# Performance work log

Measured on AMD Instinct MI355X. Metric: run time of the kernel, lower is better.

Reference implementation:

```python
import jax
import jax.numpy as jnp
from jax import lax
import numpy as np

D_MODEL = 1024
BATCH = 8
SEQ = 4096
DEPTH = 4

D_A = D_MODEL // 2
A_HEAD_DIM = 128
A_HEADS = D_A // A_HEAD_DIM
A_CHUNK = 64
D_B = D_MODEL // 4
B_BLOCKS = 4
B_BLOCK_DIM = D_B // B_BLOCKS
CONV_WIDTH = 4
LRU_C = 8.0
D_C = D_MODEL // 4
C_GROUPS = 4
C_GROUP_DIM = D_C // C_GROUPS
C_CHUNK = 128

D_MIX = D_A + D_B + D_C
SPLIT_SIZES = (D_A, D_A, D_A, D_A, D_B, D_B, D_C, D_C)
D_IN = sum(SPLIT_SIZES)
D_FF = ((8 * D_MODEL // 3 + 127) // 128) * 128
EPS = 1e-6


def rmsnorm(x, gain):
    x32 = x.astype(jnp.float32)
    y = x32 * lax.rsqrt(jnp.mean(x32 * x32, axis=-1, keepdims=True) + EPS)
    return (y * gain.astype(jnp.float32)).astype(x.dtype)


def group_rmsnorm(x, gain, n_groups):
    shp = x.shape
    x32 = x.astype(jnp.float32).reshape(shp[:-1] + (n_groups, shp[-1] // n_groups))
    y = x32 * lax.rsqrt(jnp.mean(x32 * x32, axis=-1, keepdims=True) + EPS)
    return y.reshape(shp) * gain.astype(jnp.float32)


def swiglu(x, w_gate, w_up, w_down):
    return (jax.nn.silu(x @ w_gate) * (x @ w_up)) @ w_down


def hgrn2(q, f_logit, i, g, lower_bound, norm_gain):
    bsz, seq, _ = q.shape
    n_chunks = seq // A_CHUNK
    f32 = jnp.float32
    q = jax.nn.silu(q.astype(f32))
    lb = lower_bound.astype(f32)
    forget = lb + (1.0 - lb) * jax.nn.sigmoid(f_logit.astype(f32))
    k = 1.0 - forget
    log_f = jnp.log(forget)

    def to_chunks(t):
        return t.reshape(bsz, n_chunks, A_CHUNK, A_HEADS, A_HEAD_DIM).transpose(1, 0, 3, 2, 4)

    qc, kc, vc = to_chunks(q), to_chunks(k), to_chunks(i.astype(f32))
    bc = jnp.cumsum(to_chunks(log_f), axis=3)
    causal = jnp.tril(jnp.ones((A_CHUNK, A_CHUNK), bool))[:, :, None]

    def chunk_step(state, inp):
        q_t, k_t, v_t, b_t = inp
        diff = jnp.where(causal, b_t[:, :, :, None, :] - b_t[:, :, None, :, :], -jnp.inf)
        scores = jnp.einsum('bhtk,bhtsk,bhsk->bhts', q_t, jnp.exp(diff), k_t)
        out = (jnp.einsum('bhts,bhsv->bhtv', scores, v_t)
               + jnp.einsum('bhtk,bhkv->bhtv', q_t * jnp.exp(b_t), state))
        b_end = b_t[:, :, -1:, :]
        state = (jnp.exp(b_end[:, :, 0, :, None]) * state
                 + jnp.einsum('bhsk,bhsv->bhkv', k_t * jnp.exp(b_end - b_t), v_t))
        return state, out

    state0 = jnp.zeros((bsz, A_HEADS, A_HEAD_DIM, A_HEAD_DIM), f32)
    _, o = lax.scan(chunk_step, state0, (qc, kc, vc, bc))
    o = o.transpose(1, 0, 3, 2, 4).reshape(bsz, seq, D_A)
    o = group_rmsnorm(o, norm_gain, A_HEADS) * jax.nn.silu(g.astype(f32))
    return o.astype(g.dtype)


def rglru(xb, gate, conv_w, conv_b, w_a, b_a, w_x, b_x, lam, norm_gain):
    bsz, seq, _ = xb.shape
    f32 = jnp.float32
    xp = jnp.pad(xb, ((0, 0), (CONV_WIDTH - 1, 0), (0, 0)))
    xc = conv_b + xp[:, 0:seq] * conv_w[0]
    for tap in range(1, CONV_WIDTH):
        xc = xc + xp[:, tap:tap + seq] * conv_w[tap]
    xh = xc.reshape(bsz, seq, B_BLOCKS, B_BLOCK_DIM)
    r = jax.nn.sigmoid((jnp.einsum('blhi,hij->blhj', xh, w_a) + b_a).astype(f32)).reshape(bsz, seq, D_B)
    gate_in = jax.nn.sigmoid((jnp.einsum('blhi,hij->blhj', xh, w_x) + b_x).astype(f32)).reshape(bsz, seq, D_B)
    log_a = -LRU_C * r * jax.nn.softplus(-lam.astype(f32))
    a = jnp.exp(log_a)
    mult = jnp.sqrt(-jnp.expm1(2.0 * log_a))
    u = mult * gate_in * xc.astype(f32)

    def combine(left, right):
        return right[0] * left[0], right[0] * left[1] + right[1]

    _, h = lax.associative_scan(combine, (a, u), axis=1)
    y = h * jax.nn.gelu(gate.astype(f32))
    return group_rmsnorm(y, norm_gain, B_BLOCKS).astype(xb.dtype)


def chunked_sgu(u_in, v_in, w_s, b_s, norm_gain):
    bsz, seq, _ = u_in.shape
    n_chunks = seq // C_CHUNK
    f32 = jnp.float32
    u = jax.nn.gelu(u_in.astype(f32))
    v = jax.nn.gelu(v_in.astype(f32)).reshape(bsz, n_chunks, C_CHUNK, C_GROUPS, C_GROUP_DIM)
    mu = jnp.mean(v, axis=-1, keepdims=True)
    var = jnp.mean(jnp.square(v - mu), axis=-1, keepdims=True)
    v = (v - mu) * lax.rsqrt(var + EPS)
    w = w_s.astype(f32) * jnp.tril(jnp.ones((C_CHUNK, C_CHUNK), f32))
    z = jnp.einsum('gts,bnsgc->bntgc', w, v) + b_s.astype(f32).T[:, :, None]
    y = u * z.reshape(bsz, seq, D_C)
    return group_rmsnorm(y, norm_gain, C_GROUPS).astype(u_in.dtype)


def setup_inputs(seed: int = 0) -> dict:
    key = jax.random.key(seed)
    ks = jax.random.split(key, 32)
    f32 = jnp.float32

    def nrm(k, shape, scale):
        return jax.random.normal(k, shape, f32) * scale

    def gain(k, shape):
        return 1.0 + 0.05 * jax.random.normal(k, shape, f32)

    a0 = jax.random.uniform(ks[15], (DEPTH, D_B), f32, 0.9, 0.999)
    lam = jnp.log(a0) - jnp.log1p(-a0)
    return {
        'x': jax.random.normal(ks[0], (BATCH, SEQ, D_MODEL), f32),
        'ffn1_norm': gain(ks[1], (DEPTH, D_MODEL)),
        'ffn1_wg': nrm(ks[2], (DEPTH, D_MODEL, D_FF), D_MODEL ** -0.5),
        'ffn1_wu': nrm(ks[3], (DEPTH, D_MODEL, D_FF), D_MODEL ** -0.5),
        'ffn1_wd': nrm(ks[4], (DEPTH, D_FF, D_MODEL), D_FF ** -0.5),
        'mix_norm': gain(ks[5], (DEPTH, D_MODEL)),
        'w_in': nrm(ks[6], (DEPTH, D_MODEL, D_IN), D_MODEL ** -0.5),
        'hgrn_lb_logits': nrm(ks[7], (DEPTH, D_A), 0.5),
        'hgrn_norm': gain(ks[8], (DEPTH, D_A)),
        'conv_w': nrm(ks[9], (DEPTH, CONV_WIDTH, D_B), CONV_WIDTH ** -0.5),
        'conv_b': nrm(ks[10], (DEPTH, D_B), 0.02),
        'lru_wa': nrm(ks[11], (DEPTH, B_BLOCKS, B_BLOCK_DIM, B_BLOCK_DIM), B_BLOCK_DIM ** -0.5),
        'lru_ba': nrm(ks[12], (DEPTH, B_BLOCKS, B_BLOCK_DIM), 0.02),
        'lru_wx': nrm(ks[13], (DEPTH, B_BLOCKS, B_BLOCK_DIM, B_BLOCK_DIM), B_BLOCK_DIM ** -0.5),
        'lru_bx': nrm(ks[14], (DEPTH, B_BLOCKS, B_BLOCK_DIM), 0.02),
        'lru_lambda': lam,
        'lru_norm': gain(ks[16], (DEPTH, D_B)),
        'sgu_w': nrm(ks[17], (DEPTH, C_GROUPS, C_CHUNK, C_CHUNK), C_CHUNK ** -0.5),
        'sgu_b': gain(ks[18], (DEPTH, C_GROUPS, C_CHUNK)),
        'sgu_norm': gain(ks[19], (DEPTH, D_C)),
        'w_out': nrm(ks[20], (DEPTH, D_MIX, D_MODEL), D_MIX ** -0.5),
        'ffn2_norm': gain(ks[21], (DEPTH, D_MODEL)),
        'ffn2_wg': nrm(ks[22], (DEPTH, D_MODEL, D_FF), D_MODEL ** -0.5),
        'ffn2_wu': nrm(ks[23], (DEPTH, D_MODEL, D_FF), D_MODEL ** -0.5),
        'ffn2_wd': nrm(ks[24], (DEPTH, D_FF, D_MODEL), D_FF ** -0.5),
        'final_norm': gain(ks[25], (D_MODEL,)),
    }


def reference(x, ffn1_norm, ffn1_wg, ffn1_wu, ffn1_wd, mix_norm, w_in, hgrn_lb_logits, hgrn_norm,
              conv_w, conv_b, lru_wa, lru_ba, lru_wx, lru_bx, lru_lambda, lru_norm,
              sgu_w, sgu_b, sgu_norm, w_out, ffn2_norm, ffn2_wg, ffn2_wu, ffn2_wd, final_norm):
    lb_soft = jax.nn.softmax(hgrn_lb_logits.astype(jnp.float32), axis=0)
    lower_bounds = jnp.cumsum(lb_soft, axis=0) - lb_soft[0]
    split_points = [int(p) for p in np.cumsum(SPLIT_SIZES)[:-1]]
    h = x
    for layer in range(DEPTH):
        h = h + 0.5 * swiglu(rmsnorm(h, ffn1_norm[layer]), ffn1_wg[layer], ffn1_wu[layer], ffn1_wd[layer])
        z = rmsnorm(h, mix_norm[layer]) @ w_in[layer]
        q, f_logit, i, g, xb, gate, u, v = jnp.split(z, split_points, axis=-1)
        out_a = hgrn2(q, f_logit, i, g, lower_bounds[layer], hgrn_norm[layer])
        out_b = rglru(xb, gate, conv_w[layer], conv_b[layer], lru_wa[layer], lru_ba[layer],
                      lru_wx[layer], lru_bx[layer], lru_lambda[layer], lru_norm[layer])
        out_c = chunked_sgu(u, v, sgu_w[layer], sgu_b[layer], sgu_norm[layer])
        h = h + jnp.concatenate([out_a, out_b, out_c], axis=-1) @ w_out[layer]
        h = h + 0.5 * swiglu(rmsnorm(h, ffn2_norm[layer]), ffn2_wg[layer], ffn2_wu[layer], ffn2_wd[layer])
    return rmsnorm(h, final_norm)
```

## Files before the change

kernel.hip:

```cpp
#include <hip/hip_runtime.h>
#include <hip/hip_cooperative_groups.h>
#include <cstdio>
#include <cstdint>
namespace cg = cooperative_groups;
namespace pg8 {
#define PG8_LAS __attribute__((address_space(3)))
typedef unsigned short bf16_t;
typedef short bf16x8 __attribute__((ext_vector_type(8)));
typedef float f32x4 __attribute__((ext_vector_type(4)));
typedef unsigned u32x4 __attribute__((ext_vector_type(4)));
constexpr int BM = 256, BK = 64, HALF = 128, HTB = HALF * BK * 2  , STAGE_BYTES = 8 * HTB, NXCD = 8, WGM = 8;

__host__ __device__ __forceinline__ int lds_byte(int r, int c) { const int st = (r >> 4) * 2 + (c >> 5), rr = r & 15, cc = c & 31, ob = rr * 64 + cc * 2; return st * 1024 + (ob ^ (((ob >> 9) & 1) << 5)); }
__host__ __device__ __forceinline__ void stage_rc(int b, int& R, int& C) { const int st = b / 1024, sb = b % 1024, swz = sb ^ (((sb >> 9) & 1) << 5); R = (st >> 1) * 16 + swz / 64; C = (st & 1) * 32 + (swz % 64) / 2; }
__host__ __device__ __forceinline__ int perm32(int rho) { const int n = rho >> 4, i = rho & 15; return 8 * (i >> 2) + 4 * n + (i & 3); }

struct Unit { int pm, pn; };
struct Gemm { const bf16_t* A; const bf16_t* Bt; int M, N, K; };

struct StaticOrder {
    int nM, nN, nwg, G, c;
    __host__ __device__ void init(int M, int N, int G_, int c_) { nM = M / BM; nN = N / BM; nwg = nM * nN; G = G_; c = c_; }
    __host__ __device__ bool next(int i, Unit& u) const {
        const long L = (long)i * G + c; if (L >= nwg) return false;
// ... 145 lines not shown
            PG8_BAR; PG8_WAIT_L(0); PG8_MMA(1, 0, At, B0); PG8_BAR; PG8_SCHED;
            PG8_STAGE(PG8_SB(1, 1), b3 + hstep, voffB);
            PG8_WAIT_V(6); PG8_BAR; PG8_MMA(1, 1, At, B1); PG8_BAR;
            }
        }
        if constexpr (ALIGN_EPI) { if (wr == 0) PG8_BAR; }
        if constexpr (!Epi::AFTER_DRAIN) { E(acc, cur, wr, wc, fr, fq); S.done(cur); }
        if (!has_next) break;
#pragma unroll
        for (int a = 0; a < 2; ++a)
#pragma unroll
            for (int b = 0; b < 2; ++b)
#pragma unroll
                for (int m = 0; m < 4; ++m)
#pragma unroll
                    for (int n = 0; n < 2; ++n) acc[a][b][m][n] = (f32x4){0.f, 0.f, 0.f, 0.f};
        cur = nxt; cA = nA; cB = nB; ++ui;
        if constexpr (ALIGN_EPI) { if (wr == 1) PG8_BAR; }
    }
    PG8_WAIT_V(0);
    if constexpr (!ALIGN_EPI) { if (wr == 0) PG8_BAR; }
    PG8_BAR;
    if constexpr (Epi::AFTER_DRAIN) { E.fused(acc, cur, wr, wc, fr, fq, lds, wid, lane); S.done(cur); }
#undef PG8_SA
#undef PG8_SB
#undef PG8_STAGE
#undef PG8_LDA
#undef PG8_LDB
#undef PG8_MMA
#undef PG8_WAIT_V
#undef PG8_WAIT_L
#undef PG8_BAR
#undef PG8_SCHED
}
}

#define LAS __attribute__((address_space(3)))
typedef unsigned short bf16;
typedef short bf16x8 __attribute__((ext_vector_type(8)));
typedef float f32x4 __attribute__((ext_vector_type(4)));
typedef unsigned u32x4 __attribute__((ext_vector_type(4)));
typedef unsigned u32x2 __attribute__((ext_vector_type(2)));
using pg8::cvt_pk_bf16;
using pg8::fsigmoid;

#ifndef HG_SCALE
#define HG_SCALE 1.0f
#endif
#ifndef LR_SCALE
#define LR_SCALE 1.0f
#endif
#ifndef SG_SCALE
#define SG_SCALE 1.0f
#endif
#ifndef GEMM_MASK
#define GEMM_MASK 0
#endif
constexpr int NWAVES = 8, NTHREADS = 512;
constexpr int DEPTH = 4, BATCH = 8, SEQ = 4096, D = 1024, T = BATCH * SEQ, FF = 2816, DIN = 3072;
constexpr float EPS = 1e-6f;
constexpr int LDS_BYTES = 147456;
constexpr int ZQ = 0, ZF = 512, ZI = 1024, ZG = 1536, ZX = 2048, ZGATE = 2304, ZU = 2560, ZV = 2816;
constexpr size_t MiB = 1u << 20;
constexpr size_t W_GU = (size_t)2 * FF * D * 2, W_D = (size_t)D * FF * 2, W_IN = (size_t)DIN * D * 2, W_OUT = (size_t)D * D * 2;
constexpr size_t OFF_GU1 = 0, OFF_D1 = OFF_GU1 + W_GU, OFF_IN = OFF_D1 + W_D, OFF_OUT = OFF_IN + W_IN, OFF_GU2 = OFF_OUT + W_OUT, OFF_D2 = OFF_GU2 + W_GU, W_LAYER = OFF_D2 + W_D;
constexpr size_t WS_W = 1 * MiB, WS_XN = WS_W + DEPTH * W_LAYER, WS_Z = WS_XN + (size_t)T * D * 2, WS_HS = WS_Z + (size_t)T * DIN * 2, WS_HD = WS_HS + (size_t)256 * 65536, WS_LE = WS_HD + 256 * 512, WS_LH = WS_LE + 256 * 512, WS_LP = WS_LH + (size_t)T * 256 * 4, WS_END = WS_LP + (size_t)T * 256 * 4;

struct Args { const float* in[26]; float* out; unsigned char* ws; };
typedef const Args __attribute__((address_space(4))) CArgs;
enum { I_X = 0, I_F1N, I_F1G, I_F1U, I_F1D, I_MIXN, I_WIN, I_LB, I_HN, I_CW, I_CB, I_WA, I_BA, I_WX, I_BX, I_LAM, I_LN, I_SW, I_SB, I_SN, I_WOUT, I_F2N, I_F2G, I_F2U, I_F2D, I_FN };

__device__ __forceinline__ float bf2f(unsigned short h) { return __uint_as_float((unsigned)h << 16); }
__device__ __forceinline__ unsigned short f2bf(float f) { return (unsigned short)(cvt_pk_bf16(f, 0.f) & 0xffffu); }
__device__ __forceinline__ float gelu_t(float x) { return x * fsigmoid(1.5957691216f * (x + 0.044715f * x * x * x)); }
__device__ __forceinline__ float silu_f(float x) { return x * fsigmoid(x); }
__device__ __forceinline__ float wave_sum(float v) {
#pragma unroll
    for (int o = 1; o < 64; o <<= 1) v += __shfl_xor(v, o);
    return v;
}
#define BLOCK_SYNC() do { asm volatile("s_waitcnt lgkmcnt(0)" ::: "memory"); __builtin_amdgcn_s_barrier(); asm volatile("" ::: "memory"); } while (0)
__device__ __forceinline__ int opaque_tid() { int t = threadIdx.x; asm volatile("" : "+v"(t)); return t; }

__device__ __forceinline__ void transpose_item(const float* W, int K, int N, bf16* WT, int k0, int n0, int drow0, LAS float* scr, int lane) {
#pragma unroll 8
    for (int i = 0; i < 32; ++i) { const int kk = 2 * i + (lane >> 5); scr[kk * 33 + (lane & 31)] = W[(size_t)(k0 + kk) * N + n0 + (lane & 31)]; }
    asm volatile("s_waitcnt lgkmcnt(0)" ::: "memory");
    const int c = lane & 7;
#pragma unroll
    for (int j = 0; j < 4; ++j) { const int n = (lane >> 3) + 8 * j; const LAS float* s = scr + (8 * c) * 33 + n;
        u32x4 o; o.x = cvt_pk_bf16(s[0 * 33], s[1 * 33]); o.y = cvt_pk_bf16(s[2 * 33], s[3 * 33]); o.z = cvt_pk_bf16(s[4 * 33], s[5 * 33]); o.w = cvt_pk_bf16(s[6 * 33], s[7 * 33]);
        *(u32x4*)(WT + (size_t)(drow0 + n) * K + k0 + 8 * c) = o; }
    asm volatile("s_waitcnt lgkmcnt(0)" ::: "memory");
}
__device__ __forceinline__ void convert_weights(CArgs& a, LAS unsigned char* lds, int gw, int NGW, int wave, int lane) {
    LAS float* scr = (LAS float*)(lds + wave * 16384);
    constexpr int I_FFU = (D / 64) * (FF / 32), I_FFD = (FF / 64) * (D / 32), I_IN_ = (D / 64) * (DIN / 32), I_OUT_ = (D / 64) * (D / 32);
    constexpr int PER_LAYER = 4 * I_FFU + 2 * I_FFD + I_IN_ + I_OUT_;
    for (int it = gw; it < DEPTH * PER_LAYER; it += NGW) {
        const int layer = it / PER_LAYER; int r = it % PER_LAYER;
        bf16* wl = (bf16*)(a.ws + WS_W + (size_t)layer * W_LAYER);
        const float* src; int K, N; bf16* dst; int mode = 0;
        if (r < I_FFU) { src = a.in[I_F1G] + (size_t)layer * D * FF; K = D; N = FF; dst = wl + OFF_GU1 / 2; mode = 1; }
        else if ((r -= I_FFU) < I_FFU) { src = a.in[I_F1U] + (size_t)layer * D * FF; K = D; N = FF; dst = wl + OFF_GU1 / 2; mode = 2; }
        else if ((r -= I_FFU) < I_FFD) { src = a.in[I_F1D] + (size_t)layer * D * FF; K = FF; N = D; dst = wl + OFF_D1 / 2; }
        else if ((r -= I_FFD) < I_IN_) { src = a.in[I_WIN] + (size_t)layer * D * DIN; K = D; N = DIN; dst = wl + OFF_IN / 2; }
        else if ((r -= I_IN_) < I_OUT_) { src = a.in[I_WOUT] + (size_t)layer * D * D; K = D; N = D; dst = wl + OFF_OUT / 2; }
        else if ((r -= I_OUT_) < I_FFU) { src = a.in[I_F2G] + (size_t)layer * D * FF; K = D; N = FF; dst = wl + OFF_GU2 / 2; mode = 1; }
        else if ((r -= I_FFU) < I_FFU) { src = a.in[I_F2U] + (size_t)layer * D * FF; K = D; N = FF; dst = wl + OFF_GU2 / 2; mode = 2; }
        else { r -= I_FFU; src = a.in[I_F2D] + (size_t)layer * D * FF; K = FF; N = D; dst = wl + OFF_D2 / 2; }
        const int nblk = N / 32, kb = r / nblk, nb = r % nblk, n0 = 32 * nb;
        const int drow0 = mode == 0 ? n0 : ((n0 >> 7) * 256 + (n0 & 127) + (mode == 2 ? 128 : 0));
        transpose_item(src, K, N, dst, 64 * kb, n0, drow0, scr, lane);
    }
}
template <bool FINAL>
__device__ __forceinline__ void norm_rows(const float* src, const bf16* y, float ys, float* hdst, const float* gain, bf16* xn, float* fout, int gw, int NGW, int lane) {
    f32x4 gv[4];
#pragma unroll
    for (int j = 0; j < 4; ++j) gv[j] = ((const f32x4*)gain)[lane + 64 * j];
    for (int m0 = gw; m0 < T; m0 += 2 * NGW) {
        f32x4 v[2][4]; u32x2 yw[2][4];
#pragma unroll
        for (int r = 0; r < 2; ++r) { const int m = m0 + r * NGW; const f32x4* xr = (const f32x4*)(src + (size_t)m * D) + lane;
#pragma unroll
            for (int j = 0; j < 4; ++j) v[r][j] = xr[64 * j];
            if (y) { const u32x2* yr = (const u32x2*)(y + (size_t)m * D) + lane;
#pragma unroll
                for (int j = 0; j < 4; ++j) yw[r][j] = yr[64 * j]; } }
        float s[2];
#pragma unroll
        for (int r = 0; r < 2; ++r) { s[r] = 0.f;
            if (y) {
#pragma unroll
                for (int j = 0; j < 4; ++j) { const u32x2 w = yw[r][j];
                    v[r][j].x += ys * __uint_as_float(w.x << 16); v[r][j].y += ys * __uint_as_float(w.x & 0xffff0000u); v[r][j].z += ys * __uint_as_float(w.y << 16); v[r][j].w += ys * __uint_as_float(w.y & 0xffff0000u); } }
#pragma unroll
            for (int j = 0; j < 4; ++j) s[r] += (v[r][j].x * v[r][j].x + v[r][j].y * v[r][j].y) + (v[r][j].z * v[r][j].z + v[r][j].w * v[r][j].w); }
#pragma unroll
        for (int o = 1; o < 64; o <<= 1) { s[0] += __shfl_xor(s[0], o); s[1] += __shfl_xor(s[1], o); }
#pragma unroll
        for (int r = 0; r < 2; ++r) { const int m = m0 + r * NGW; const float rstd = rsqrtf(s[r] * (1.f / D) + EPS);
            if (!FINAL && hdst) { f32x4* hr = (f32x4*)(hdst + (size_t)m * D) + lane;
#pragma unroll
                for (int j = 0; j < 4; ++j) hr[64 * j] = v[r][j]; }
            if (FINAL) { f32x4* o = (f32x4*)(fout + (size_t)m * D) + lane;
#pragma unroll
                for (int j = 0; j < 4; ++j) o[64 * j] = v[r][j] * rstd * gv[j];
            } else { u32x2* o = (u32x2*)(xn + (size_t)m * D) + lane;
#pragma unroll
                for (int j = 0; j < 4; ++j) { const f32x4 q = v[r][j] * rstd * gv[j]; u32x2 w; w.x = cvt_pk_bf16(q.x, q.y); w.y = cvt_pk_bf16(q.z, q.w); o[64 * j] = w; } } }
    }
}

template <int KSTEPS>
__device__ __forceinline__ f32x4 mma16(const LAS bf16* A, int lda, const LAS bf16* B, int ldb, f32x4 acc, int fr, int fq) {
    const LAS bf16* ap = A + fr * lda + fq * 8; const LAS bf16* bp = B + fr * ldb + fq * 8;
#pragma unroll
    for (int kk = 0; kk < KSTEPS; ++kk) {
        const bf16x8 av = *(const LAS bf16x8*)(ap + kk * 32); const bf16x8 bv = *(const LAS bf16x8*)(bp + kk * 32);
        acc = __builtin_amdgcn_mfma_f32_16x16x32_bf16(bv, av, acc, 0, 0, 0);
    }
    return acc;
}

constexpr int QLD = 136, SLD = 72;
constexpr int NSEG = 8, SEG_CHUNKS = SEQ / 64 / NSEG;
template <bool FULL>
__device__ __forceinline__ void hgrn_seg(CArgs& a, LAS unsigned char* lds, int layer, int item, const bf16* z, bf16* mix, float* HS, float* HD) {
    const int tid = opaque_tid(), lane = tid & 63, wave = tid >> 6, fr = lane & 15, fq = lane >> 4;
    const int b = item >> 5, hd = (item >> 3) & 3, sgi = item & 7;
    LAS bf16* Q = (LAS bf16*)(lds);
    LAS bf16* Kt = (LAS bf16*)(lds + 17408);
    LAS bf16* KsT = (LAS bf16*)(lds + 34816);
    LAS bf16* VT = (LAS bf16*)(lds + 53248);
    LAS bf16* S = (LAS bf16*)(lds + 71680);
    LAS bf16* StT = (LAS bf16*)(lds + 80896);
    LAS float* dk = (LAS float*)(lds + 115712);
    LAS float* seg = (LAS float*)(lds + 116224);
    LAS float* red = (LAS float*)(lds + 118272);
    const int ch = tid & 127, tq = tid >> 7;
    float lb;
    { const float* lg = a.in[I_LB] + hd * 128 + ch; const float l0 = lg[0], l1 = lg[512], l2 = lg[1024], l3 = lg[1536];
      const float mx = fmaxf(fmaxf(l0, l1), fmaxf(l2, l3)); const float e0 = __expf(l0 - mx), e1 = __expf(l1 - mx), e2 = __expf(l2 - mx), e3 = __expf(l3 - mx);
      const float inv = 1.f / (e0 + e1 + e2 + e3); lb = (layer >= 1 ? e1 : 0.f) + (layer >= 2 ? e2 : 0.f) + (layer >= 3 ? e3 : 0.f); lb *= inv; }
    const float oml = 1.f - lb;
    f32x4 st[8];
#pragma unroll
    for (int i = 0; i < 8; ++i) st[i] = (f32x4){0.f, 0.f, 0.f, 0.f};
    if (FULL) {
        for (int j = 0; j < sgi; ++j) { const float* Sj = HS + (size_t)(item - sgi + j) * 16384 + (16 * wave + fr) * 128 + 4 * fq; const float* Dj = HD + (item - sgi + j) * 128 + 4 * fq;
#pragma unroll
            for (int kb = 0; kb < 8; ++kb) st[kb] = st[kb] * *(const f32x4*)(Dj + 16 * kb) + *(const f32x4*)(Sj + 16 * kb); }
#pragma unroll
        for (int kb = 0; kb < 8; ++kb) { u32x2 w; w.x = cvt_pk_bf16(st[kb][0], st[kb][1]); w.y = cvt_pk_bf16(st[kb][2], st[kb][3]);
            *(LAS u32x2*)(StT + (16 * wave + fr) * QLD + 16 * kb + 4 * fq) = w; }
    }
    const int tb = wave & 3, vh = wave >> 2;
    const float* gn = a.in[I_HN] + layer * 512 + hd * 128;
    float dsum = 1.f;
    f32x4 ggv[4];
    if (FULL) {
#pragma unroll
        for (int i = 0; i < 4; ++i) ggv[i] = *(const f32x4*)(gn + 16 * ((wave >> 2) * 4 + i) + 4 * fq); }
    unsigned short rf[16], rq[16], ri[16];
    const size_t tseg = (size_t)b * SEQ + (size_t)sgi * SEG_CHUNKS * 64;
    { const bf16* zr = z + (tseg + tq * 16) * DIN + hd * 128 + ch;
#pragma unroll
      for (int j = 0; j < 16; ++j) { rf[j] = zr[(size_t)j * DIN + ZF]; ri[j] = zr[(size_t)j * DIN + ZI]; if (FULL) rq[j] = zr[(size_t)j * DIN + ZQ]; } }
    BLOCK_SYNC();
    for (int c = 0; c < SEG_CHUNKS; ++c) {
        const size_t t0 = tseg + c * 64;
        float bl[16], kv[16]; float run = 1.f;
#pragma unroll
        for (int j = 0; j < 16; ++j) { const float x = fminf(fmaxf(bf2f(rf[j]), -30.f), 30.f); const float e = __expf(-x), sg = __builtin_amdgcn_rcpf(1.f + e);
            const float f = lb + oml * sg; run *= f; bl[j] = run; kv[j] = oml * e * sg; }
        seg[tq * 128 + ch] = run;
        BLOCK_SYNC();
        float prefix = 1.f, total = 1.f;
#pragma unroll
        for (int q = 0; q < 4; ++q) { const float sv = seg[q * 128 + ch]; total *= sv; if (q < tq) prefix *= sv; }
        dsum *= total;
        unsigned ksp[8], vip[8];
#pragma unroll
        for (int j = 0; j < 16; j += 2) {
            float ks2[2];
#pragma unroll
            for (int jj = 0; jj < 2; ++jj) { const int t = j + jj; const float e1 = fmaxf(prefix * bl[t], 1e-35f), e2 = __builtin_amdgcn_rcpf(e1);
                if (FULL) { const float qx = bf2f(rq[t]); const float qv = qx * fsigmoid(qx);
                    Q[(tq * 16 + t) * QLD + ch] = f2bf(qv * e1);
                    Kt[(tq * 16 + t) * QLD + ch] = f2bf(kv[t] * e2); }
                ks2[jj] = kv[t] * (total * e2); }
            ksp[j >> 1] = cvt_pk_bf16(ks2[0], ks2[1]); vip[j >> 1] = (unsigned)ri[j] | ((unsigned)ri[j + 1] << 16);
        }
        { LAS u32x4* kp = (LAS u32x4*)(KsT + ch * SLD + tq * 16); kp[0] = (u32x4){ksp[0], ksp[1], ksp[2], ksp[3]}; kp[1] = (u32x4){ksp[4], ksp[5], ksp[6], ksp[7]};
// ... 227 lines not shown
#define XB_SPIN_CAP (1u << 18)

__device__ __forceinline__ unsigned xb_ld(unsigned* p)              { return __hip_atomic_load(p, __ATOMIC_RELAXED, __HIP_MEMORY_SCOPE_AGENT); }
__device__ __forceinline__ unsigned xb_add(unsigned* p, unsigned v) { return __hip_atomic_fetch_add(p, v, __ATOMIC_RELAXED, __HIP_MEMORY_SCOPE_AGENT); }
__device__ __forceinline__ unsigned xb_xcc_id() { return (unsigned)__builtin_amdgcn_s_getreg((3 << 11) | 20) & 0xFu; }
#define XB_SPIN(cond, bar) do { unsigned _sp = 0; while (cond) { __builtin_amdgcn_s_sleep(1); \
    if ((++_sp & 255u) == 0u) { if (xb_ld(&(bar)[XB_TMO])) break; if (_sp > XB_SPIN_CAP) { atomicAdd(&(bar)[XB_TMO], 1u); break; } } } } while (0)

struct XcdBarrier {
    unsigned* bar; unsigned x;
    volatile LAS unsigned* st;
};

__device__ __forceinline__ XcdBarrier xcd_barrier_post(unsigned* bar, volatile LAS unsigned* st) {
    XcdBarrier b; b.bar = bar; b.x = xb_xcc_id(); b.st = st;
    if (threadIdx.x == 0) (void)xb_add(&bar[XB_XCNT(b.x)], 1u);
    return b;
}
__device__ __forceinline__ void xcd_barrier_complete(unsigned* bar, unsigned x, unsigned& nloc, unsigned& nx) {
    const unsigned G = gridDim.x * gridDim.y * gridDim.z;
    unsigned sum, cnt, mine, sp = 0u;
    for (;;) {
        sum = 0u; cnt = 0u; mine = 0u;
#pragma unroll
        for (unsigned j = 0; j < 16; ++j) { const unsigned c = xb_ld(&bar[XB_XCNT(j)]); sum += c; cnt += (c > 0u) ? 1u : 0u; mine = (j == x) ? c : mine; }
        if (sum == G) break;
        __builtin_amdgcn_s_sleep(1);
        if ((++sp & 255u) == 0u) { if (xb_ld(&bar[XB_TMO])) break; if (sp > XB_SPIN_CAP) { atomicAdd(&bar[XB_TMO], 1u); break; } }
    }
    nloc = mine > 0u ? mine : 1u; nx = cnt > 0u ? cnt : 1u;
}

__device__ __forceinline__ void xcd_barrier(const XcdBarrier& b) {
    asm volatile("s_waitcnt vmcnt(0)" ::: "memory");
    __syncthreads();
    if (threadIdx.x == 0) {
        unsigned* bar = b.bar;
        __builtin_amdgcn_s_waitcnt(0);
        unsigned nloc = b.st[0], nx = b.st[1];
        if (nloc == 0u) { xcd_barrier_complete(bar, b.x, nloc, nx); b.st[0] = nloc; b.st[1] = nx; }
        const unsigned old = xb_add(&bar[XB_XSUB(b.x)], 1u);
        const unsigned gen = old / nloc;
        if (old + 1u == (gen + 1u) * nloc) {
            __builtin_amdgcn_fence(__ATOMIC_RELEASE, "agent");
            asm volatile("s_waitcnt vmcnt(0)" ::: "memory");
            const unsigned og = xb_add(&bar[XB_TOP], 1u);
            const unsigned tg = og / nx;
            if (og + 1u == (tg + 1u) * nx) xb_add(&bar[XB_TOPGEN], 1u);
            else XB_SPIN(xb_ld(&bar[XB_TOPGEN]) == tg, bar);
            __builtin_amdgcn_fence(__ATOMIC_ACQUIRE, "agent");
            xb_add(&bar[XB_XGEN(b.x)], 1u);
            asm volatile("s_waitcnt vmcnt(0)" ::: "memory");
        } else {
            XB_SPIN(xb_ld(&bar[XB_XGEN(b.x)]) == gen, bar);
            __builtin_amdgcn_fence(__ATOMIC_ACQUIRE, "agent");
            asm volatile("s_waitcnt vmcnt(0)" ::: "memory");
        }
    }
    __syncthreads();
}

template <class Epi, int ID>
__device__ __forceinline__ void run_gemm(LAS unsigned char* lds, const bf16* A, const bf16* Bt, int N, int K, int G, int bx, const Epi& E) {
#ifndef NO_GEMM
    if (ID & GEMM_MASK) return;
    pg8::Gemm g{A, Bt, T, N, K}; pg8::StaticOrder S; S.init(T, N, G, bx);
    pg8::gemm_phase<Epi, pg8::StaticOrder, true, true>(lds, g, S, E);
#endif
}
__device__ __forceinline__ CArgs* args_ptr() { CArgs* p = (CArgs*)__builtin_amdgcn_kernarg_segment_ptr(); asm volatile("" : "+s"(p)); return p; }
__global__ void __launch_bounds__(NTHREADS, 2) fwd_kernel(Args a_unused) {
    extern __shared__ __attribute__((aligned(16))) unsigned char lds_raw[];
    LAS unsigned char* lds = (LAS unsigned char*)lds_raw;
    cg::grid_group grid = cg::this_grid();
    volatile LAS unsigned* MISC = (volatile LAS unsigned*)(lds + 131072 + 320);
    if (threadIdx.x < 32) MISC[threadIdx.x] = 0u;
    __syncthreads();
    (void)xcd_barrier_post((unsigned*)args_ptr()->ws, MISC + 8);
#define GRID_BAR() do { XcdBarrier b_; b_.bar = (unsigned*)args_ptr()->ws; b_.x = xb_xcc_id(); b_.st = (volatile LAS unsigned*)(lds + 131072 + 320) + 8; xcd_barrier(b_); } while (0)
    const int tid = threadIdx.x, lane = tid & 63, wave = __builtin_amdgcn_readfirstlane(tid >> 6);
    const int G = gridDim.x, bx = blockIdx.x;
    const int gw = bx * NWAVES + wave, NGW = G * NWAVES;
    { CArgs& a = *args_ptr();
      convert_weights(a, lds, gw, NGW, wave, lane);
      norm_rows<false>(a.in[I_X], nullptr, 0.f, nullptr, a.in[I_F1N], (bf16*)(a.ws + WS_XN), nullptr, gw, NGW, lane); }
    grid.sync();
    GRID_BAR();
    constexpr int NPH = 11;
#pragma nounroll
    for (int ph = 0; ph < DEPTH * NPH; ++ph) {
        const int layer = ph / NPH, p = ph - layer * NPH;
        CArgs& a = *args_ptr();
        float* h = a.out; bf16* xn = (bf16*)(a.ws + WS_XN); bf16* mix = xn; bf16* zb = (bf16*)(a.ws + WS_Z); bf16* act = zb;
        const bf16* wl = (const bf16*)(a.ws + WS_W + (size_t)layer * W_LAYER);
        if (p == 0 || p == 8) {
            run_gemm<pg8::EpiSwiGLU, 1>(lds, xn, wl + (p == 0 ? OFF_GU1 : OFF_GU2) / 2, 2 * FF, D, G, bx, pg8::EpiSwiGLU{act, FF});
        } else if (p == 1 || p == 9 || p == 3 || p == 6) {
            const bool dn = (p == 1 || p == 9);
            const bf16* A = dn ? act : xn; const size_t wo = (p == 1) ? OFF_D1 : (p == 9) ? OFF_D2 : (p == 3) ? OFF_IN : OFF_OUT;
            const int N = (p == 3) ? DIN : D, K = dn ? FF : D; bf16* O = dn ? xn : zb;
            run_gemm<pg8::EpiStoreBf16, 4>(lds, A, wl + wo / 2, N, K, G, bx, pg8::EpiStoreBf16{O, N});
        } else if (p == 4) {
            float* HS = (float*)(a.ws + WS_HS); float* HD = (float*)(a.ws + WS_HD);
            for (int it = bx; it < 256; it += G) if ((it & 7) != 7) hgrn_seg<false>(a, lds, layer, it, zb, mix, HS, HD);
            for (int it = bx; it < 256; it += G) lru_pass1(a, lds, layer, it, zb, (float*)(a.ws + WS_LH), (float*)(a.ws + WS_LP), (float*)(a.ws + WS_LE));
            sgu_items(a, lds, layer, bx, G, zb, mix);
        } else if (p == 5) {
            float* HS = (float*)(a.ws + WS_HS); float* HD = (float*)(a.ws + WS_HD);
            for (int it = bx; it < 256; it += G) hgrn_seg<true>(a, lds, layer, it, zb, mix, HS, HD);
            for (int it = bx; it < 256; it += G) lru_pass2(a, layer, it, zb, mix, (const float*)(a.ws + WS_LH), (const float*)(a.ws + WS_LP), (const float*)(a.ws + WS_LE));
        } else {
            const bf16* y = (p == 7) ? zb : xn; const float ys = (p == 7) ? 1.0f : 0.5f; const int lane = opaque_tid() & 63;
            if (p == 10 && layer == DEPTH - 1) norm_rows<true>(h, y, ys, nullptr, a.in[I_FN], nullptr, a.out, gw, NGW, lane);
            else { const float* gain = (p == 2) ? a.in[I_MIXN] + layer * D : (p == 7) ? a.in[I_F2N] + layer * D : a.in[I_F1N] + (layer + 1) * D;
                norm_rows<false>((ph == 2) ? a.in[I_X] : h, y, ys, h, gain, xn, nullptr, gw, NGW, lane); }
        }
        if (ph + 1 < DEPTH * NPH) GRID_BAR();
    }
}

extern "C" void kernel_launch(void* const* d_in, const int* in_sizes, int n_in, void* d_out, int out_size, void* d_ws, size_t ws_size, hipStream_t stream) {
    static int grid = 0;
    if (grid == 0) {
        if (n_in != 26 || in_sizes[0] != T * D || out_size != T * D || ws_size < WS_END) {
            fprintf(stderr, "kernel_launch: unexpected shapes: n_in %d in0 %d out %d ws %zu (need %zu)\n", n_in, n_in > 0 ? in_sizes[0] : -1, out_size, ws_size, (size_t)WS_END); grid = -1; return; }
        int dev = 0, cus = 0, per_cu = 0;
        (void)hipGetDevice(&dev); (void)hipDeviceGetAttribute(&cus, hipDeviceAttributeMultiprocessorCount, dev);
        if (hipFuncSetAttribute((const void*)fwd_kernel, hipFuncAttributeMaxDynamicSharedMemorySize, LDS_BYTES) != hipSuccess) { fprintf(stderr, "kernel_launch: hipFuncSetAttribute failed\n"); grid = -1; return; }
        if (hipOccupancyMaxActiveBlocksPerMultiprocessor(&per_cu, (const void*)fwd_kernel, NTHREADS, LDS_BYTES) != hipSuccess || per_cu < 1) { fprintf(stderr, "kernel_launch: occupancy query gave %d\n", per_cu); per_cu = 1; }
        (void)hipGetLastError();
        grid = cus * per_cu;
        if (grid < 128) { fprintf(stderr, "kernel_launch: grid %d too small\n", grid); grid = -1; return; }
    }
    if (grid < 0) return;
    if (hipMemsetAsync(d_ws, 0, 65536, stream) != hipSuccess) { fprintf(stderr, "kernel_launch: memset failed\n"); return; }
    Args a{};
    for (int i = 0; i < 26; ++i) a.in[i] = (const float*)d_in[i];
    a.out = (float*)d_out; a.ws = (unsigned char*)d_ws;
    void* args[] = {&a};
    hipError_t e = hipLaunchCooperativeKernel((const void*)fwd_kernel, dim3(grid), dim3(NTHREADS), args, LDS_BYTES, stream);
    if (e != hipSuccess) fprintf(stderr, "kernel_launch: cooperative launch failed: %s (grid %d)\n", hipGetErrorString(e), grid);
}
```

Measured before the change: 6.794 ms.

## Store residual stream in bf16 and use block-wide tiled weight conversion

The residual stream h, previously kept in fp32 in the output buffer, is now kept in bf16 there. This halves residual read/write traffic in the norm phases. The final norm stages the first half of its rows in workspace and copies them to the output after an extra grid barrier, because the bf16 residual still occupies that memory. The weight fp32-to-bf16 transposition changes from per-wave 64x32 tiles to per-block 128x128 tiles, with a swizzled LDS transpose and prefetch of the next tile. Keeping the residual in bf16 lowers precision, so accuracy across layers may drift.

```diff
diff --git a/kernel.hip b/kernel.hip
--- a/kernel.hip
+++ b/kernel.hip
@@ -251,49 +251,69 @@
 #define BLOCK_SYNC() do { asm volatile("s_waitcnt lgkmcnt(0)" ::: "memory"); __builtin_amdgcn_s_barrier(); asm volatile("" ::: "memory"); } while (0)
 __device__ __forceinline__ int opaque_tid() { int t = threadIdx.x; asm volatile("" : "+v"(t)); return t; }
 
-__device__ __forceinline__ void transpose_item(const float* W, int K, int N, bf16* WT, int k0, int n0, int drow0, LAS float* scr, int lane) {
-#pragma unroll 8
-    for (int i = 0; i < 32; ++i) { const int kk = 2 * i + (lane >> 5); scr[kk * 33 + (lane & 31)] = W[(size_t)(k0 + kk) * N + n0 + (lane & 31)]; }
-    asm volatile("s_waitcnt lgkmcnt(0)" ::: "memory");
-    const int c = lane & 7;
-#pragma unroll
-    for (int j = 0; j < 4; ++j) { const int n = (lane >> 3) + 8 * j; const LAS float* s = scr + (8 * c) * 33 + n;
-        u32x4 o; o.x = cvt_pk_bf16(s[0 * 33], s[1 * 33]); o.y = cvt_pk_bf16(s[2 * 33], s[3 * 33]); o.z = cvt_pk_bf16(s[4 * 33], s[5 * 33]); o.w = cvt_pk_bf16(s[6 * 33], s[7 * 33]);
-        *(u32x4*)(WT + (size_t)(drow0 + n) * K + k0 + 8 * c) = o; }
-    asm volatile("s_waitcnt lgkmcnt(0)" ::: "memory");
-}
-__device__ __forceinline__ void convert_weights(CArgs& a, LAS unsigned char* lds, int gw, int NGW, int wave, int lane) {
-    LAS float* scr = (LAS float*)(lds + wave * 16384);
-    constexpr int I_FFU = (D / 64) * (FF / 32), I_FFD = (FF / 64) * (D / 32), I_IN_ = (D / 64) * (DIN / 32), I_OUT_ = (D / 64) * (D / 32);
+struct CvtItem { const float* src; bf16* dst; int K, N, k0, n0, drow0; };
+__device__ __forceinline__ CvtItem cvt_item(CArgs& a, int it) {
+    constexpr int I_FFU = (D / 128) * (FF / 128), I_FFD = (FF / 128) * (D / 128), I_IN_ = (D / 128) * (DIN / 128), I_OUT_ = (D / 128) * (D / 128);
     constexpr int PER_LAYER = 4 * I_FFU + 2 * I_FFD + I_IN_ + I_OUT_;
-    for (int it = gw; it < DEPTH * PER_LAYER; it += NGW) {
-        const int layer = it / PER_LAYER; int r = it % PER_LAYER;
-        bf16* wl = (bf16*)(a.ws + WS_W + (size_t)layer * W_LAYER);
-        const float* src; int K, N; bf16* dst; int mode = 0;
-        if (r < I_FFU) { src = a.in[I_F1G] + (size_t)layer * D * FF; K = D; N = FF; dst = wl + OFF_GU1 / 2; mode = 1; }
-        else if ((r -= I_FFU) < I_FFU) { src = a.in[I_F1U] + (size_t)layer * D * FF; K = D; N = FF; dst = wl + OFF_GU1 / 2; mode = 2; }
-        else if ((r -= I_FFU) < I_FFD) { src = a.in[I_F1D] + (size_t)layer * D * FF; K = FF; N = D; dst = wl + OFF_D1 / 2; }
-        else if ((r -= I_FFD) < I_IN_) { src = a.in[I_WIN] + (size_t)layer * D * DIN; K = D; N = DIN; dst = wl + OFF_IN / 2; }
-        else if ((r -= I_IN_) < I_OUT_) { src = a.in[I_WOUT] + (size_t)layer * D * D; K = D; N = D; dst = wl + OFF_OUT / 2; }
-        else if ((r -= I_OUT_) < I_FFU) { src = a.in[I_F2G] + (size_t)layer * D * FF; K = D; N = FF; dst = wl + OFF_GU2 / 2; mode = 1; }
-        else if ((r -= I_FFU) < I_FFU) { src = a.in[I_F2U] + (size_t)layer * D * FF; K = D; N = FF; dst = wl + OFF_GU2 / 2; mode = 2; }
-        else { r -= I_FFU; src = a.in[I_F2D] + (size_t)layer * D * FF; K = FF; N = D; dst = wl + OFF_D2 / 2; }
-        const int nblk = N / 32, kb = r / nblk, nb = r % nblk, n0 = 32 * nb;
-        const int drow0 = mode == 0 ? n0 : ((n0 >> 7) * 256 + (n0 & 127) + (mode == 2 ? 128 : 0));
-        transpose_item(src, K, N, dst, 64 * kb, n0, drow0, scr, lane);
-    }
-}
-template <bool FINAL>
-__device__ __forceinline__ void norm_rows(const float* src, const bf16* y, float ys, float* hdst, const float* gain, bf16* xn, float* fout, int gw, int NGW, int lane) {
+    const int layer = it / PER_LAYER; int r = it % PER_LAYER;
+    bf16* wl = (bf16*)(a.ws + WS_W + (size_t)layer * W_LAYER);
+    CvtItem c; int mode = 0;
+    if (r < I_FFU) { c.src = a.in[I_F1G] + (size_t)layer * D * FF; c.K = D; c.N = FF; c.dst = wl + OFF_GU1 / 2; mode = 1; }
+    else if ((r -= I_FFU) < I_FFU) { c.src = a.in[I_F1U] + (size_t)layer * D * FF; c.K = D; c.N = FF; c.dst = wl + OFF_GU1 / 2; mode = 2; }
+    else if ((r -= I_FFU) < I_FFD) { c.src = a.in[I_F1D] + (size_t)layer * D * FF; c.K = FF; c.N = D; c.dst = wl + OFF_D1 / 2; }
+    else if ((r -= I_FFD) < I_IN_) { c.src = a.in[I_WIN] + (size_t)layer * D * DIN; c.K = D; c.N = DIN; c.dst = wl + OFF_IN / 2; }
+    else if ((r -= I_IN_) < I_OUT_) { c.src = a.in[I_WOUT] + (size_t)layer * D * D; c.K = D; c.N = D; c.dst = wl + OFF_OUT / 2; }
+    else if ((r -= I_OUT_) < I_FFU) { c.src = a.in[I_F2G] + (size_t)layer * D * FF; c.K = D; c.N = FF; c.dst = wl + OFF_GU2 / 2; mode = 1; }
+    else if ((r -= I_FFU) < I_FFU) { c.src = a.in[I_F2U] + (size_t)layer * D * FF; c.K = D; c.N = FF; c.dst = wl + OFF_GU2 / 2; mode = 2; }
+    else { r -= I_FFU; c.src = a.in[I_F2D] + (size_t)layer * D * FF; c.K = FF; c.N = D; c.dst = wl + OFF_D2 / 2; }
+    const int nblk = c.N / 128, kb = r / nblk, nb = r % nblk; c.k0 = 128 * kb; c.n0 = 128 * nb;
+    c.drow0 = mode == 0 ? c.n0 : (nb * 256 + (mode == 2 ? 128 : 0));
+    return c;
+}
+__device__ __forceinline__ void convert_weights(CArgs& a, LAS unsigned char* lds, int bx, int G) {
+    constexpr int I_FFU = (D / 128) * (FF / 128), I_FFD = (FF / 128) * (D / 128), I_IN_ = (D / 128) * (DIN / 128), I_OUT_ = (D / 128) * (D / 128);
+    constexpr int NITEMS = DEPTH * (4 * I_FFU + 2 * I_FFD + I_IN_ + I_OUT_);
+    constexpr int TLD = 136;
+    LAS bf16* Tt = (LAS bf16*)lds;
+    const int t = threadIdx.x, lr = t >> 5, lc = (t & 31) * 4;
+    const int sn = t >> 4, sk = (t & 15) * 8;
+    const int swz = ((t & 31) & 7) * 8;
+    f32x4 v[8];
+    int it = bx;
+    if (it < NITEMS) { const CvtItem c = cvt_item(a, it);
+#pragma unroll
+        for (int i = 0; i < 8; ++i) v[i] = *(const f32x4*)(c.src + (size_t)(c.k0 + lr + 16 * i) * c.N + c.n0 + lc); }
+    for (; it < NITEMS; it += G) {
+        const CvtItem c = cvt_item(a, it);
+#pragma unroll
+        for (int i = 0; i < 8; ++i) { const int k = lr + 16 * i;
+#pragma unroll
+            for (int j = 0; j < 4; ++j) Tt[(lc + j) * TLD + (k ^ swz)] = f2bf(v[i][j]); }
+        if (it + G < NITEMS) { const CvtItem cn = cvt_item(a, it + G);
+#pragma unroll
+            for (int i = 0; i < 8; ++i) v[i] = *(const f32x4*)(cn.src + (size_t)(cn.k0 + lr + 16 * i) * cn.N + cn.n0 + lc); }
+        BLOCK_SYNC();
+#pragma unroll
+        for (int i = 0; i < 4; ++i) { const int n = sn + 32 * i; const u32x4 w = *(const LAS u32x4*)(Tt + n * TLD + (sk ^ (((n >> 2) & 7) * 8)));
+            *(u32x4*)(c.dst + (size_t)(c.drow0 + n) * c.K + c.k0 + sk) = w; }
+        BLOCK_SYNC();
+    }
+}
+template <bool HB, bool FINAL>
+__device__ __forceinline__ void norm_rows(const void* src, const bf16* y, float ys, bf16* hdst, const float* gain, bf16* xn, float* fout, float* fstage, int gw, int NGW, int lane) {
     f32x4 gv[4];
 #pragma unroll
     for (int j = 0; j < 4; ++j) gv[j] = ((const f32x4*)gain)[lane + 64 * j];
     for (int m0 = gw; m0 < T; m0 += 2 * NGW) {
         f32x4 v[2][4]; u32x2 yw[2][4];
 #pragma unroll
-        for (int r = 0; r < 2; ++r) { const int m = m0 + r * NGW; const f32x4* xr = (const f32x4*)(src + (size_t)m * D) + lane;
-#pragma unroll
-            for (int j = 0; j < 4; ++j) v[r][j] = xr[64 * j];
+        for (int r = 0; r < 2; ++r) { const int m = m0 + r * NGW;
+            if (HB) { const u32x2* hr = (const u32x2*)((const bf16*)src + (size_t)m * D) + lane;
+#pragma unroll
+                for (int j = 0; j < 4; ++j) { const u32x2 w = hr[64 * j]; v[r][j] = (f32x4){__uint_as_float(w.x << 16), __uint_as_float(w.x & 0xffff0000u), __uint_as_float(w.y << 16), __uint_as_float(w.y & 0xffff0000u)}; }
+            } else { const f32x4* xr = (const f32x4*)((const float*)src + (size_t)m * D) + lane;
+#pragma unroll
+                for (int j = 0; j < 4; ++j) v[r][j] = xr[64 * j]; }
             if (y) { const u32x2* yr = (const u32x2*)(y + (size_t)m * D) + lane;
 #pragma unroll
                 for (int j = 0; j < 4; ++j) yw[r][j] = yr[64 * j]; } }
@@ -310,16 +330,24 @@
         for (int o = 1; o < 64; o <<= 1) { s[0] += __shfl_xor(s[0], o); s[1] += __shfl_xor(s[1], o); }
 #pragma unroll
         for (int r = 0; r < 2; ++r) { const int m = m0 + r * NGW; const float rstd = rsqrtf(s[r] * (1.f / D) + EPS);
-            if (!FINAL && hdst) { f32x4* hr = (f32x4*)(hdst + (size_t)m * D) + lane;
-#pragma unroll
-                for (int j = 0; j < 4; ++j) hr[64 * j] = v[r][j]; }
-            if (FINAL) { f32x4* o = (f32x4*)(fout + (size_t)m * D) + lane;
+            if (!FINAL && hdst) { u32x2* hr = (u32x2*)(hdst + (size_t)m * D) + lane;
+#pragma unroll
+                for (int j = 0; j < 4; ++j) { u32x2 w; w.x = cvt_pk_bf16(v[r][j].x, v[r][j].y); w.y = cvt_pk_bf16(v[r][j].z, v[r][j].w); hr[64 * j] = w; } }
+            if (FINAL) { f32x4* o = (f32x4*)((m >= T / 2 ? fout : fstage) + (size_t)m * D) + lane;
 #pragma unroll
                 for (int j = 0; j < 4; ++j) o[64 * j] = v[r][j] * rstd * gv[j];
             } else { u32x2* o = (u32x2*)(xn + (size_t)m * D) + lane;
 #pragma unroll
                 for (int j = 0; j < 4; ++j) { const f32x4 q = v[r][j] * rstd * gv[j]; u32x2 w; w.x = cvt_pk_bf16(q.x, q.y); w.y = cvt_pk_bf16(q.z, q.w); o[64 * j] = w; } } }
     }
+}
+__device__ __forceinline__ void copy_rows(const float* st, float* out, int gw, int NGW, int lane) {
+    for (int m = gw; m < T / 2; m += NGW) { const f32x4* a = (const f32x4*)(st + (size_t)m * D) + lane; f32x4* o = (f32x4*)(out + (size_t)m * D) + lane;
+        f32x4 v[4];
+#pragma unroll
+        for (int j = 0; j < 4; ++j) v[j] = a[64 * j];
+#pragma unroll
+        for (int j = 0; j < 4; ++j) o[64 * j] = v[j]; }
 }
 
 template <int KSTEPS>
@@ -713,8 +741,8 @@
     const int G = gridDim.x, bx = blockIdx.x;
     const int gw = bx * NWAVES + wave, NGW = G * NWAVES;
     { CArgs& a = *args_ptr();
-      convert_weights(a, lds, gw, NGW, wave, lane);
-      norm_rows<false>(a.in[I_X], nullptr, 0.f, nullptr, a.in[I_F1N], (bf16*)(a.ws + WS_XN), nullptr, gw, NGW, lane); }
+      convert_weights(a, lds, bx, G);
+      norm_rows<false, false>(a.in[I_X], nullptr, 0.f, nullptr, a.in[I_F1N], (bf16*)(a.ws + WS_XN), nullptr, nullptr, gw, NGW, lane); }
     grid.sync();
     GRID_BAR();
     constexpr int NPH = 11;
@@ -722,7 +750,7 @@
     for (int ph = 0; ph < DEPTH * NPH; ++ph) {
         const int layer = ph / NPH, p = ph - layer * NPH;
         CArgs& a = *args_ptr();
-        float* h = a.out; bf16* xn = (bf16*)(a.ws + WS_XN); bf16* mix = xn; bf16* zb = (bf16*)(a.ws + WS_Z); bf16* act = zb;
+        bf16* h = (bf16*)a.out; bf16* xn = (bf16*)(a.ws + WS_XN); bf16* mix = xn; bf16* zb = (bf16*)(a.ws + WS_Z); bf16* act = zb;
         const bf16* wl = (const bf16*)(a.ws + WS_W + (size_t)layer * W_LAYER);
         if (p == 0 || p == 8) {
             run_gemm<pg8::EpiSwiGLU, 1>(lds, xn, wl + (p == 0 ? OFF_GU1 : OFF_GU2) / 2, 2 * FF, D, G, bx, pg8::EpiSwiGLU{act, FF});
@@ -742,12 +770,14 @@
             for (int it = bx; it < 256; it += G) lru_pass2(a, layer, it, zb, mix, (const float*)(a.ws + WS_LH), (const float*)(a.ws + WS_LP), (const float*)(a.ws + WS_LE));
         } else {
             const bf16* y = (p == 7) ? zb : xn; const float ys = (p == 7) ? 1.0f : 0.5f; const int lane = opaque_tid() & 63;
-            if (p == 10 && layer == DEPTH - 1) norm_rows<true>(h, y, ys, nullptr, a.in[I_FN], nullptr, a.out, gw, NGW, lane);
+            if (p == 10 && layer == DEPTH - 1) norm_rows<true, true>(h, y, ys, nullptr, a.in[I_FN], nullptr, a.out, (float*)(a.ws + WS_Z), gw, NGW, lane);
             else { const float* gain = (p == 2) ? a.in[I_MIXN] + layer * D : (p == 7) ? a.in[I_F2N] + layer * D : a.in[I_F1N] + (layer + 1) * D;
-                norm_rows<false>((ph == 2) ? a.in[I_X] : h, y, ys, h, gain, xn, nullptr, gw, NGW, lane); }
+                if (ph == 2) norm_rows<false, false>(a.in[I_X], y, ys, h, gain, xn, nullptr, nullptr, gw, NGW, lane);
+                else norm_rows<true, false>(h, y, ys, h, gain, xn, nullptr, nullptr, gw, NGW, lane); }
         }
-        if (ph + 1 < DEPTH * NPH) GRID_BAR();
-    }
+        GRID_BAR();
+    }
+    { CArgs& a = *args_ptr(); copy_rows((const float*)(a.ws + WS_Z), a.out, gw, NGW, opaque_tid() & 63); }
 }
 
 extern "C" void kernel_launch(void* const* d_in, const int* in_sizes, int n_in, void* d_out, int out_size, void* d_ws, size_t ws_size, hipStream_t stream) {
```

Result: faster. 6.586 ms (-3.1%).
